# Kernel optimization log

Hardware: AMD Instinct MI355X
Metric: run time of the kernel (lower is better)

Reference implementation:

```python
import math
import jax, jax.numpy as jnp
from jax import lax

D_MODEL = 1024
BATCH = 1
SEQ = 16384
DEPTH = 2
DEC_BATCH = 8
DEC_SEQ = 4096

HEAD_DIM = 64
FNET_WIDTH = D_MODEL // 2
FNET_GROUPS = FNET_WIDTH // HEAD_DIM
RWKV_WIDTH = D_MODEL - FNET_WIDTH
RWKV_HEADS = RWKV_WIDTH // HEAD_DIM
DECAY_LORA = 64
ICLR_LORA = 64
GATE_LORA = 128
R_OFF = 0
K_OFF = RWKV_WIDTH
V_OFF = 2 * RWKV_WIDTH
WD_OFF = 3 * RWKV_WIDTH
AD_OFF = WD_OFF + 2 * DECAY_LORA
GD_OFF = AD_OFF + 2 * ICLR_LORA
RWKV_IN = GD_OFF + GATE_LORA
MIX0_IN = FNET_WIDTH + RWKV_IN
GN_EPS = 64e-5
DIFF_HEADS = D_MODEL // (2 * HEAD_DIM)
DIFF_QK_DIM = HEAD_DIM
DIFF_V_DIM = 2 * HEAD_DIM
DIFF_Q_WIDTH = DIFF_HEADS * 2 * DIFF_QK_DIM
DIFF_V_WIDTH = DIFF_HEADS * DIFF_V_DIM
ROPE_THETA = 10000.0
Q_BLOCK = 128
SUBLN_EPS = 1e-5
D_FF = (11 * D_MODEL) // 4
CONV_W = 3
NORM_EPS = 1e-6
N_EVEN = (DEPTH + 1) // 2
N_ODD = DEPTH // 2


def rms_norm(x, g, eps=NORM_EPS):
    xf = x.astype(jnp.float32)
    y = xf * lax.rsqrt(jnp.mean(xf * xf, axis=-1, keepdims=True) + eps)
    return (y * g.astype(jnp.float32)).astype(x.dtype)


def shift_prev(z):
    return jnp.pad(z[:, :-1], ((0, 0), (1, 0), (0, 0)))


def shift_next(z):
    return jnp.pad(z[:, 1:], ((0, 0), (0, 1), (0, 0)))


def rotary(x):
    s_len, dim = x.shape[1], x.shape[-1]
    half = dim // 2
    inv_freq = ROPE_THETA ** (-jnp.arange(half, dtype=jnp.float32) / half)
    ang = jnp.arange(s_len, dtype=jnp.float32)[:, None] * inv_freq[None, :]
    bshape = (1, s_len) + (1,) * (x.ndim - 3) + (half,)
    cos = jnp.cos(ang).reshape(bshape)
    sin = jnp.sin(ang).reshape(bshape)
    xf = x.astype(jnp.float32)
    x1, x2 = xf[..., :half], xf[..., half:]
    return jnp.concatenate([x1 * cos - x2 * sin, x2 * cos + x1 * sin], axis=-1).astype(x.dtype)


def to_heads(t):
    return t.reshape(t.shape[:-1] + (RWKV_HEADS, HEAD_DIM))


def wkv7_scan(r, decay, k, v, a, b):
    bsz, _, nh, n = r.shape

    def step(state, inp):
        r_t, w_t, k_t, v_t, a_t, b_t = inp
        sa = jnp.einsum('bhvk,bhk->bhv', state, a_t)
        state = (state * w_t[:, :, None, :] + sa[..., None] * b_t[:, :, None, :]
                 + v_t[..., None] * k_t[:, :, None, :])
        y = jnp.einsum('bhvk,bhk->bhv', state, r_t)
        return state, y

    xs = tuple(jnp.swapaxes(t, 0, 1) for t in (r, decay, k, v, a, b))
    s0 = jnp.zeros((bsz, nh, n, n), jnp.float32)
    _, y = lax.scan(step, s0, xs)
    return jnp.swapaxes(y, 0, 1)


def rwkv7_bidirectional(z, w0, w2, a0, a2, g2, k_k, k_a, r_k, lnx_g, lnx_b):
    bsz, s_len, _ = z.shape
    f32 = jnp.float32
    zf = z.astype(f32)
    r = zf[..., R_OFF:R_OFF + RWKV_WIDTH]
    k = zf[..., K_OFF:K_OFF + RWKV_WIDTH]
    v = zf[..., V_OFF:V_OFF + RWKV_WIDTH]
    wd = zf[..., WD_OFF:AD_OFF].reshape(bsz, s_len, 2, DECAY_LORA)
    ad = zf[..., AD_OFF:GD_OFF].reshape(bsz, s_len, 2, ICLR_LORA)
    gd = zf[..., GD_OFF:RWKV_IN]
    w_log = -jax.nn.softplus(-(w0.astype(f32) + jnp.einsum('bsdr,drc->bsdc', jnp.tanh(wd), w2.astype(f32)))) - 0.5
    decay = jnp.exp(-jnp.exp(w_log))
    iclr = jax.nn.sigmoid(a0.astype(f32) + jnp.einsum('bsdr,drc->bsdc', ad, a2.astype(f32)))
    gate = jax.nn.sigmoid(gd) @ g2.astype(f32)
    kk = to_heads(k * k_k.astype(f32))
    kk = kk / jnp.maximum(jnp.sqrt(jnp.sum(kk * kk, axis=-1, keepdims=True)), 1e-12)
    r_h, v_h = to_heads(r), to_heads(v)
    r_kf = r_k.astype(f32)
    y = jnp.zeros_like(r_h)
    bonus = jnp.zeros((bsz, s_len, RWKV_HEADS, 1), f32)
    for d in range(2):
        a_d = to_heads(iclr[:, :, d])
        k_d = to_heads(k * (1.0 + (iclr[:, :, d] - 1.0) * k_a.astype(f32)))
        ins = (r_h, to_heads(decay[:, :, d]), k_d, v_h, -kk, kk * a_d)
        if d == 1:
            ins = tuple(t[:, ::-1] for t in ins)
        y_d = wkv7_scan(*ins)
        if d == 1:
            y_d = y_d[:, ::-1]
        y = y + y_d
        bonus = bonus + jnp.sum(r_h * k_d * r_kf, axis=-1, keepdims=True)
    mu = jnp.mean(y, axis=-1, keepdims=True)
    var = jnp.mean(jnp.square(y - mu), axis=-1, keepdims=True)
    yn = ((y - mu) * lax.rsqrt(var + GN_EPS)).reshape(bsz, s_len, RWKV_WIDTH)
    yn = yn * lnx_g.astype(f32) + lnx_b.astype(f32)
    out = (yn + (bonus * v_h).reshape(bsz, s_len, RWKV_WIDTH)) * gate
    return out.astype(z.dtype)


def fourier_rwkv_mixer(h, w_in, mu_prev, mu_next, w0, w2, a0, a2, g2, k_k, k_a, r_k, lnx_g, lnx_b, w_out):
    bsz, s_len, _ = h.shape
    z = h @ w_in
    u = z[..., :FNET_WIDTH]
    zr = z[..., FNET_WIDTH:]
    zr = zr + mu_prev * (shift_prev(zr) - zr) + mu_next * (shift_next(zr) - zr)
    ug = u.astype(jnp.float32).reshape(bsz, s_len, FNET_GROUPS, HEAD_DIM)
    f = jnp.fft.fft2(ug, axes=(1, 3), norm='ortho').real
    f = f.reshape(bsz, s_len, FNET_WIDTH).astype(h.dtype)
    y_rwkv = rwkv7_bidirectional(zr, w0, w2, a0, a2, g2, k_k, k_a, r_k, lnx_g, lnx_b)
    return jnp.concatenate([f, y_rwkv], axis=-1) @ w_out


def diff_attention(h, w_qkv, lq1, lk1, lq2, lk2, subln_g, w_o, lambda_init):
    bsz, s_len, _ = h.shape
    f32 = jnp.float32
    qkv = h @ w_qkv
    q = qkv[..., :DIFF_Q_WIDTH].reshape(bsz, s_len, DIFF_HEADS, 2, DIFF_QK_DIM)
    k = qkv[..., DIFF_Q_WIDTH:2 * DIFF_Q_WIDTH].reshape(bsz, s_len, DIFF_HEADS, 2, DIFF_QK_DIM)
    v = qkv[..., 2 * DIFF_Q_WIDTH:].reshape(bsz, s_len, DIFF_HEADS, DIFF_V_DIM)
    q = rotary(q) * (DIFF_QK_DIM ** -0.5)
    k = rotary(k)
    lam = (jnp.exp(jnp.sum(lq1.astype(f32) * lk1.astype(f32)))
           - jnp.exp(jnp.sum(lq2.astype(f32) * lk2.astype(f32))) + lambda_init)
    n_blk = s_len // Q_BLOCK
    qb = jnp.moveaxis(q.reshape(bsz, n_blk, Q_BLOCK, DIFF_HEADS, 2, DIFF_QK_DIM), 1, 0)

    def block(q_blk):
        s = jnp.einsum('bqhcd,bkhcd->bhcqk', q_blk, k).astype(f32)
        p = jax.nn.softmax(s, axis=-1)
        attn = (p[:, :, 0] - lam * p[:, :, 1]).astype(v.dtype)
        return jnp.einsum('bhqk,bkhe->bqhe', attn, v)

    o = lax.map(block, qb)
    o = jnp.moveaxis(o, 0, 1).reshape(bsz, s_len, DIFF_HEADS, DIFF_V_DIM)
    o = rms_norm(o, subln_g, SUBLN_EPS) * (1.0 - lambda_init)
    return o.reshape(bsz, s_len, DIFF_V_WIDTH) @ w_o


def conv_ffn(h, w_up, conv_w, conv_b, w_down):
    u = h @ w_up
    u = conv_w[0] * shift_prev(u) + conv_w[1] * u + conv_w[2] * shift_next(u) + conv_b
    val, gate = u[..., :D_FF], u[..., D_FF:]
    return (jax.nn.gelu(gate, approximate=True) * val) @ w_down


def setup_inputs(seed: int = 0) -> dict:
    key = jax.random.key(seed)
    ks = iter(jax.random.split(key, 48))
    f32 = jnp.float32

    def nrm(shape, scale):
        return scale * jax.random.normal(next(ks), shape, f32)

    def gain(shape):
        return 1.0 + 0.05 * jax.random.normal(next(ks), shape, f32)

    return {
        'x_prompt': nrm((BATCH, SEQ, D_MODEL), 1.0),
        'x_sample': nrm((DEC_BATCH, DEC_SEQ, D_MODEL), 1.0),
        'mix0_norm_pre': gain((N_EVEN, D_MODEL)),
        'mix0_norm_post': gain((N_EVEN, D_MODEL)),
        'w_in0': nrm((N_EVEN, D_MODEL, MIX0_IN), D_MODEL ** -0.5),
        'mu_prev': jax.random.uniform(next(ks), (N_EVEN, RWKV_IN), f32, 0.0, 0.5),
        'mu_next': jax.random.uniform(next(ks), (N_EVEN, RWKV_IN), f32, 0.0, 0.5),
        'decay_w0': jax.random.uniform(next(ks), (N_EVEN, 2, RWKV_WIDTH), f32, -5.0, 1.0),
        'decay_w2': nrm((N_EVEN, 2, DECAY_LORA, RWKV_WIDTH), 0.5 * DECAY_LORA ** -0.5),
        'iclr_a0': nrm((N_EVEN, 2, RWKV_WIDTH), 0.1),
        'iclr_a2': nrm((N_EVEN, 2, ICLR_LORA, RWKV_WIDTH), 0.5 * ICLR_LORA ** -0.5),
        'gate_g2': nrm((N_EVEN, GATE_LORA, RWKV_WIDTH), GATE_LORA ** -0.5),
        'k_k': 0.85 + nrm((N_EVEN, RWKV_WIDTH), 0.05),
        'k_a': 1.0 + nrm((N_EVEN, RWKV_WIDTH), 0.05),
        'r_k': nrm((N_EVEN, RWKV_HEADS, HEAD_DIM), 0.1),
        'lnx_g': gain((N_EVEN, RWKV_WIDTH)),
        'lnx_b': nrm((N_EVEN, RWKV_WIDTH), 0.01),
        'w_out0': nrm((N_EVEN, D_MODEL, D_MODEL), D_MODEL ** -0.5),
        'mix1_norm_pre': gain((N_ODD, D_MODEL)),
        'mix1_norm_post': gain((N_ODD, D_MODEL)),
        'w_qkv1': nrm((N_ODD, D_MODEL, 2 * DIFF_Q_WIDTH + DIFF_V_WIDTH), D_MODEL ** -0.5),
        'lambda_q1': nrm((N_ODD, DIFF_QK_DIM), 0.1),
        'lambda_k1': nrm((N_ODD, DIFF_QK_DIM), 0.1),
        'lambda_q2': nrm((N_ODD, DIFF_QK_DIM), 0.1),
        'lambda_k2': nrm((N_ODD, DIFF_QK_DIM), 0.1),
        'subln_g': gain((N_ODD, DIFF_V_DIM)),
        'w_o1': nrm((N_ODD, DIFF_V_WIDTH, D_MODEL), DIFF_V_WIDTH ** -0.5),
        'ffn_norm_pre': gain((DEPTH, D_MODEL)),
        'ffn_norm_post': gain((DEPTH, D_MODEL)),
        'w_up': nrm((DEPTH, D_MODEL, 2 * D_FF), D_MODEL ** -0.5),
        'conv_w': nrm((DEPTH, CONV_W, 2 * D_FF), CONV_W ** -0.5),
        'conv_b': nrm((DEPTH, 2 * D_FF), 0.01),
        'w_down': nrm((DEPTH, D_FF, D_MODEL), D_FF ** -0.5),
    }


def reference(x_prompt, x_sample,
              mix0_norm_pre, mix0_norm_post, w_in0, mu_prev, mu_next, decay_w0, decay_w2,
              iclr_a0, iclr_a2, gate_g2, k_k, k_a, r_k, lnx_g, lnx_b, w_out0,
              mix1_norm_pre, mix1_norm_post, w_qkv1, lambda_q1, lambda_k1, lambda_q2, lambda_k2,
              subln_g, w_o1,
              ffn_norm_pre, ffn_norm_post, w_up, conv_w, conv_b, w_down):
    def trunk(x):
        for layer in range(DEPTH):
            if layer % 2 == 0:
                i = layer // 2
                h = rms_norm(x, mix0_norm_pre[i])
                h = fourier_rwkv_mixer(h, w_in0[i], mu_prev[i], mu_next[i], decay_w0[i], decay_w2[i],
                                       iclr_a0[i], iclr_a2[i], gate_g2[i], k_k[i], k_a[i], r_k[i],
                                       lnx_g[i], lnx_b[i], w_out0[i])
                x = x + rms_norm(h, mix0_norm_post[i])
            else:
                i = layer // 2
                lambda_init = 0.8 - 0.6 * math.exp(-0.3 * layer)
                h = rms_norm(x, mix1_norm_pre[i])
                h = diff_attention(h, w_qkv1[i], lambda_q1[i], lambda_k1[i], lambda_q2[i], lambda_k2[i],
                                   subln_g[i], w_o1[i], lambda_init)
                x = x + rms_norm(h, mix1_norm_post[i])
            h = rms_norm(x, ffn_norm_pre[layer])
            h = conv_ffn(h, w_up[layer], conv_w[layer], conv_b[layer], w_down[layer])
            x = x + rms_norm(h, ffn_norm_post[layer])
        return x

    y_prompt = trunk(x_prompt)
    y_sample = trunk(x_sample)
    return (y_prompt, y_sample)
```

## Files before the change

kernel.hip:

```cpp
#include <hip/hip_runtime.h>
#include <hip/hip_cooperative_groups.h>
#include <cstdio>
#include <cstdint>
namespace cg = cooperative_groups;

#define DI __device__ __forceinline__
#define LAS __attribute__((address_space(3)))
typedef unsigned short bf16_t;
typedef short bf16x8 __attribute__((ext_vector_type(8)));
typedef short s16x4 __attribute__((ext_vector_type(4)));
typedef float f32x2 __attribute__((ext_vector_type(2)));
typedef float f32x4 __attribute__((ext_vector_type(4)));
typedef float f32x16 __attribute__((ext_vector_type(16)));
typedef unsigned u32x2 __attribute__((ext_vector_type(2)));
typedef unsigned u32x4 __attribute__((ext_vector_type(4)));

constexpr int T = 49152, DM = 1024, TPR = 16384, SL = 4096;
constexpr int NIN = 2560;
constexpr int ZR = 1920, MIXIN = 2432;
constexpr int FF = 2816, NUP = 5632;
constexpr int NBLK = 256;
constexpr float LAMBDA_INIT = 0.35550906759f;

constexpr size_t MiB = 1u << 20;
constexpr size_t WS_WIN = 1 * MiB, WS_WG = 7 * MiB, WS_WOUT0 = 8 * MiB, WS_WUP = 10 * MiB, WS_WDN = 32 * MiB, WS_WQKV = 43 * MiB, WS_WO = 49 * MiB;
constexpr size_t WS_ROPE = 51 * MiB, WS_BONUS = 55 * MiB, WS_DFT = 58 * MiB, WS_HNRAW = 122 * MiB, WS_B = 220 * MiB, WS_END = 512 * MiB;
constexpr size_t WS_HN = WS_HNRAW + 256 * 2048;
constexpr size_t WS_RKV = WS_B, WS_LD = WS_B + 144 * MiB, WS_GATE = WS_B + 180 * MiB, WS_YC = WS_B + 228 * MiB;
constexpr size_t WS_RAWB = WS_B, WS_ACT = WS_B, WS_Q = WS_B, WS_K = WS_B + 96 * MiB, WS_V = WS_B + 192 * MiB;
constexpr size_t WS_ATMP = WS_DFT;
constexpr size_t DO_UTS = 0, DO_UTP = 64 * MiB, DO_YF = 0, DO_YB = 48 * MiB, DO_SC = 146 * MiB, DO_SS = 166 * MiB;

constexpr int LDS_BYTES = 148480;
#ifndef PHMASK
#define PHMASK 0xFFFF
#endif
#define PH(k) ((PHMASK >> (k)) & 1)
#ifndef DUPMASK
#define DUPMASK 0
#endif
#define REP(k) for (int rep_ = 0; rep_ < 1 + ((DUPMASK >> (k)) & 1); ++rep_)

struct Args { const float* in[33]; float* out; unsigned char* ws; };

DI unsigned cvtpk(float lo, float hi) { unsigned r; asm volatile("v_cvt_pk_bf16_f32 %0, %1, %2" : "=v"(r) : "v"(lo), "v"(hi)); return r; }
DI unsigned short f2bf(float f) { return (unsigned short)(cvtpk(f, f) & 0xffffu); }
DI float bf2f(unsigned h) { return __uint_as_float(h << 16); }
DI float bflo(unsigned w) { return __uint_as_float(w << 16); }
DI float bfhi(unsigned w) { return __uint_as_float(w & 0xffff0000u); }
DI float dppf(float v, const int ctrl) { return v; }
#define DPPF(v, ctrl) __builtin_bit_cast(float, __builtin_amdgcn_update_dpp(0, __builtin_bit_cast(int, (v)), (ctrl), 0xf, 0xf, true))
DI float red8(float v) { v += DPPF(v, 0xB1); v += DPPF(v, 0x4E); v += DPPF(v, 0x141); return v; }
DI float red16(float v) { v = red8(v); v += DPPF(v, 0x128); return v; }
DI float wave_sum(float v) {
#pragma unroll
    for (int o = 1; o < 64; o <<= 1) v += __shfl_xor(v, o);
    return v;
}
DI float sigmoidf_(float x) { return __builtin_amdgcn_rcpf(1.f + __expf(-x)); }
DI bool is_first(int t) { return t == 0 || (t >= TPR && (t & (SL - 1)) == 0); }
DI bool is_last(int t) { return t == TPR - 1 || (t >= TPR && (t & (SL - 1)) == SL - 1); }
DI int seq_pos(int t) { return t < TPR ? t : (t & (SL - 1)); }
DI const float* xin_row(const float* xp, const float* xs, int t) { return t < TPR ? xp + (size_t)t * DM : xs + (size_t)(t - TPR) * DM; }

namespace pg8 {
constexpr int BM = 256, BK = 64, HALF = 128, HTB = HALF * BK * 2, NXCD = 8, WGM = 8;
DI int lds_byte(int r, int c) { const int st = (r >> 4) * 2 + (c >> 5), rr = r & 15, cc = c & 31, ob = rr * 64 + cc * 2; return st * 1024 + (ob ^ (((ob >> 9) & 1) << 5)); }
DI void stage_rc(int b, int& R, int& C) { const int st = b / 1024, sb = b % 1024, swz = sb ^ (((sb >> 9) & 1) << 5); R = (st >> 1) * 16 + swz / 64; C = (st & 1) * 32 + (swz % 64) / 2; }
DI int perm32(int rho) { const int n = rho >> 4, i = rho & 15; return 8 * (i >> 2) + 4 * n + (i & 3); }

struct Unit { int pm, pn; };
struct Gemm { const bf16_t* A; const bf16_t* Bt; int K, lda, ldb; };

struct Sched {
    int nM, nN, nwg, G, c, tpb; size_t a_tstep, b_tstep, b_batch;
    DI void init(int nM_, int nN_, int G_, int c_, size_t a_tstep_, size_t b_tstep_, int tpb_, size_t b_batch_) {
        nM = nM_; nN = nN_; nwg = nM * nN; G = G_; c = c_; a_tstep = a_tstep_; b_tstep = b_tstep_; tpb = tpb_; b_batch = b_batch_; }
    DI bool next(int i, Unit& u) const {
        const long L = (long)i * G + c; if (L >= nwg) return false;
        int wgid = (int)L; { const int q = nwg / NXCD, r = nwg % NXCD, xcd = wgid % NXCD, off = wgid / NXCD; wgid = (xcd < r ? xcd * (q + 1) : r * (q + 1) + (xcd - r) * q) + off; }
        const int nig = WGM * nN, gid = wgid / nig, fm = gid * WGM, gsz = (nM - fm) < WGM ? (nM - fm) : WGM;
        u.pm = fm + ((wgid % nig) % gsz); u.pn = (wgid % nig) / gsz; return true;
    }
    DI size_t aoff(const Unit& u) const { return (size_t)(u.pm % tpb) * a_tstep; }
    DI size_t boff(const Unit& u) const { return (size_t)(u.pm / tpb) * b_batch + (size_t)u.pn * b_tstep; }
};
// ... 427 lines not shown
    }
    if (gpre) {
        float s = 0.f, t = 0.f;
#pragma unroll
        for (int j = 0; j < 4; ++j) { s += (va[j].x * va[j].x + va[j].y * va[j].y) + (va[j].z * va[j].z + va[j].w * va[j].w); t += (vb[j].x * vb[j].x + vb[j].y * vb[j].y) + (vb[j].z * vb[j].z + vb[j].w * vb[j].w); }
        const float rsa = rsqrtf(wave_sum(s) * (1.f / DM) + 1e-6f), rsb = rsqrtf(wave_sum(t) * (1.f / DM) + 1e-6f);
#pragma unroll
        for (int j = 0; j < 4; ++j) { const f32x4 g = *((const f32x4*)gpre + lane + 64 * j); const f32x4 ya = va[j] * rsa * g, yb = vb[j] * rsb * g;
            u32x2 w; w.x = cvtpk(ya.x, ya.y); w.y = cvtpk(ya.z, ya.w); *((u32x2*)hna + lane + 64 * j) = w;
            u32x2 w2; w2.x = cvtpk(yb.x, yb.y); w2.y = cvtpk(yb.z, yb.w); *((u32x2*)hnb + lane + 64 * j) = w2; }
    }
}

typedef const __attribute__((address_space(4))) Args* ArgsP;
DI ArgsP getargs() { unsigned long long kp = (unsigned long long)__builtin_amdgcn_kernarg_segment_ptr(); asm volatile("" : "+s"(kp)); return (ArgsP)kp; }
#define WSB (getargs()->ws)
#define DOB ((unsigned char*)getargs()->out)
#define x_prompt (getargs()->in[0])
#define x_sample (getargs()->in[1])
#define W_IN ((bf16_t*)(WSB + WS_WIN))
#define W_G ((bf16_t*)(WSB + WS_WG))
#define W_OUT0 ((bf16_t*)(WSB + WS_WOUT0))
#define W_UP ((bf16_t*)(WSB + WS_WUP))
#define W_DN ((bf16_t*)(WSB + WS_WDN))
#define W_QKV ((bf16_t*)(WSB + WS_WQKV))
#define W_O ((bf16_t*)(WSB + WS_WO))
#define ROPEC ((float*)(WSB + WS_ROPE))
#define ROPES (ROPEC + TPR * 32)
#define BONUS ((float*)(WSB + WS_BONUS))
#define DFTM ((bf16_t*)(WSB + WS_DFT))
#define HN ((bf16_t*)(WSB + WS_HN))
#define RKV ((bf16_t*)(WSB + WS_RKV))
#define LDB ((bf16_t*)(WSB + WS_LD))
#define GATE ((bf16_t*)(WSB + WS_GATE))
#define YC ((bf16_t*)(WSB + WS_YC))
#define RAWB ((bf16_t*)(WSB + WS_RAWB))
#define ACT ((bf16_t*)(WSB + WS_ACT))
#define QB ((bf16_t*)(WSB + WS_Q))
#define KB ((bf16_t*)(WSB + WS_K))
#define VB ((bf16_t*)(WSB + WS_V))
#define UTS ((bf16_t*)(DOB + DO_UTS))
#define UTP ((bf16_t*)(DOB + DO_UTP))
#define YF ((bf16_t*)(DOB + DO_YF))
#define YB ((bf16_t*)(DOB + DO_YB))
#define YCS ((bf16_t*)(WSB + 448 * MiB))
#define SSB ((bf16_t*)(DOB + DO_SS))

template <bool WITH_P, bool FROM_STATE, bool WITH_Y, bool STORE_E>
DI void scan_unit(LAS unsigned char* lds, const int sq, const int h, const int d, const int seg, const int nseg) {
    int tid_l = threadIdx.x; asm volatile("" : "+v"(tid_l)); const int tid = tid_l, lane = tid & 63, wave = __builtin_amdgcn_readfirstlane(tid >> 6);
    const int s0 = sq == 0 ? 0 : TPR + (sq - 1) * SL, len = sq == 0 ? TPR : SL, seglen = len / nseg, p0 = seg * seglen;
    const int u = sq * 16 + h * 2 + d;
    float* EST = (float*)(DOB + 96 * MiB); float* PST = (float*)(DOB + 128 * MiB);
    LAS float* Aa = (LAS float*)lds; LAS float* Bb = Aa + 4096; LAS float* Kd = Bb + 4096; LAS float* Rr = Kd + 4096; LAS float* Vv = Rr + 4096; LAS float* Wd = Vv + 4096;
    LAS float* WL = Wd + 4096; LAS float* AL = WL + 4096; LAS float* Yb = AL + 4096; LAS float* Sx = Yb; LAS float* We = Yb + 4096;
    const float* w0 = getargs()->in[7] + d * 512 + h * 64; const float* w2 = getargs()->in[8] + (size_t)d * 64 * 512 + h * 64;
    const float* a0 = getargs()->in[9] + d * 512 + h * 64; const float* a2 = getargs()->in[10] + (size_t)d * 64 * 512 + h * 64;
    const float* kkp = getargs()->in[12] + h * 64; const float* kap = getargs()->in[13] + h * 64; const float* rkp = getargs()->in[14] + h * 64;
    bf16_t* YD = d ? YB : YF; float* BON = BONUS + (size_t)d * T * 8;
    const int mt0 = 2 * (wave & 1), ntile = wave >> 1;
    bf16x8 bw[2], ba[2];
#pragma unroll
    for (int ks = 0; ks < 2; ++ks) { float fw[8], fa[8];
#pragma unroll
        for (int j = 0; j < 8; ++j) { const int k = ks * 32 + (lane >> 4) * 8 + j; fw[j] = w2[(size_t)k * 512 + ntile * 16 + (lane & 15)]; fa[j] = a2[(size_t)k * 512 + ntile * 16 + (lane & 15)]; }
        u32x4 pw = {cvtpk(fw[0], fw[1]), cvtpk(fw[2], fw[3]), cvtpk(fw[4], fw[5]), cvtpk(fw[6], fw[7])}; bw[ks] = __builtin_bit_cast(bf16x8, pw);
        u32x4 pa = {cvtpk(fa[0], fa[1]), cvtpk(fa[2], fa[3]), cvtpk(fa[4], fa[5]), cvtpk(fa[6], fa[7])}; ba[ks] = __builtin_bit_cast(bf16x8, pa); }
    const int pi = tid >> 3, pc = (tid & 7) * 8;
    f32x4 w0v[2], a0v[2], kkv[2], kav[2], rkv[2];
#pragma unroll
    for (int hh = 0; hh < 2; ++hh) { w0v[hh] = *(const f32x4*)(w0 + pc + 4 * hh); a0v[hh] = *(const f32x4*)(a0 + pc + 4 * hh); kkv[hh] = *(const f32x4*)(kkp + pc + 4 * hh);
        kav[hh] = *(const f32x4*)(kap + pc + 4 * hh); rkv[hh] = *(const f32x4*)(rkp + pc + 4 * hh); }
    const int rl = lane >> 3, cgp = lane & 7, row = 8 * wave + rl;
    float st[8], sp[8];
#pragma unroll
    for (int j = 0; j < 8; ++j) { st[j] = 0.f; sp[j] = (8 * cgp + j == row) ? 1.f : 0.f; }
    if (FROM_STATE) {
        const float* e0 = EST + ((size_t)(u * 8 + 0) * 64 + row) * 64 + 8 * cgp;
#pragma unroll
        for (int j = 0; j < 8; ++j) st[j] = e0[j];
        for (int i = 1; i < seg; ++i) {
#pragma unroll
            for (int j = 0; j < 8; ++j) Sx[row * 64 + 8 * cgp + j] = st[j];
            __syncthreads();
            const float* ei = EST + ((size_t)(u * 8 + i) * 64 + row) * 64 + 8 * cgp; const float* pp = PST + (size_t)(u * 8 + i) * 4096 + 8 * cgp;
            float ac[8];
#pragma unroll
            for (int j = 0; j < 8; ++j) ac[j] = ei[j];
            for (int k = 0; k < 64; ++k) { const float sk = Sx[row * 64 + k]; const f32x4 q0 = *(const f32x4*)(pp + k * 64), q1 = *(const f32x4*)(pp + k * 64 + 4);
#pragma unroll
                for (int j = 0; j < 4; ++j) { ac[j] += sk * q0[j]; ac[4 + j] += sk * q1[j]; } }
#pragma unroll
            for (int j = 0; j < 8; ++j) st[j] = ac[j];
            __syncthreads();
        }
    }
    f32x2 st2[4], sp2[4];
#pragma unroll
    for (int j = 0; j < 4; ++j) { st2[j] = (f32x2){st[2 * j], st[2 * j + 1]}; sp2[j] = (f32x2){sp[2 * j], sp[2 * j + 1]}; }
    const int nch = seglen / 64;
    u32x4 pr, pk_, pv; bf16x8 fa_w[2][2], fa_a[2][2];
#define SCAN_TOK(c, i) (d ? (s0 + len - 1 - (p0 + (c) * 64 + (i))) : (s0 + p0 + (c) * 64 + (i)))
#define SCAN_LOAD(c) do { const int t_ = SCAN_TOK(c, pi); const bf16_t* rp = RKV + (size_t)t_ * 1536 + h * 64 + pc; \
    pr = *(const u32x4*)rp; pk_ = *(const u32x4*)(rp + 512); pv = *(const u32x4*)(rp + 1024); \
    _Pragma("unroll") for (int mm = 0; mm < 2; ++mm) { const int ta_ = SCAN_TOK(c, (mt0 + mm) * 16 + (lane & 15)); const bf16_t* lp = LDB + (size_t)ta_ * 384 + d * 64 + (lane >> 4) * 8; \
        fa_w[mm][0] = *(const bf16x8*)lp; fa_w[mm][1] = *(const bf16x8*)(lp + 32); fa_a[mm][0] = *(const bf16x8*)(lp + 128); fa_a[mm][1] = *(const bf16x8*)(lp + 160); } } while (0)
    SCAN_LOAD(0);
    for (int c = 0; c < nch; ++c) {
#pragma unroll
        for (int mm = 0; mm < 2; ++mm) { f32x4 cw_ = {0.f, 0.f, 0.f, 0.f}, ca_ = {0.f, 0.f, 0.f, 0.f};
          cw_ = __builtin_amdgcn_mfma_f32_16x16x32_bf16(fa_w[mm][0], bw[0], cw_, 0, 0, 0); cw_ = __builtin_amdgcn_mfma_f32_16x16x32_bf16(fa_w[mm][1], bw[1], cw_, 0, 0, 0);
          ca_ = __builtin_amdgcn_mfma_f32_16x16x32_bf16(fa_a[mm][0], ba[0], ca_, 0, 0, 0); ca_ = __builtin_amdgcn_mfma_f32_16x16x32_bf16(fa_a[mm][1], ba[1], ca_, 0, 0, 0);
#pragma unroll
          for (int j = 0; j < 4; ++j) { const int rr = (mt0 + mm) * 16 + (lane >> 4) * 4 + j, cc = ntile * 16 + (lane & 15); WL[rr * 64 + cc] = cw_[j]; AL[rr * 64 + cc] = ca_[j]; } }
        __syncthreads();
        f32x4 r4[2], v4[2], kd4[2], a4[2], b4[2];
        { const unsigned prw[4] = {pr.x, pr.y, pr.z, pr.w}, pkw[4] = {pk_.x, pk_.y, pk_.z, pk_.w}, pvw[4] = {pv.x, pv.y, pv.z, pv.w};
          f32x4 ic[2], kk4[2]; float ss = 0.f, bp = 0.f;
#pragma unroll
          for (int hh = 0; hh < 2; ++hh) { const f32x4 wl = *(const LAS f32x4*)(WL + pi * 64 + pc + 4 * hh), al = *(const LAS f32x4*)(AL + pi * 64 + pc + 4 * hh);
              r4[hh] = (f32x4){bflo(prw[2 * hh]), bfhi(prw[2 * hh]), bflo(prw[2 * hh + 1]), bfhi(prw[2 * hh + 1])};
              const f32x4 k4 = {bflo(pkw[2 * hh]), bfhi(pkw[2 * hh]), bflo(pkw[2 * hh + 1]), bfhi(pkw[2 * hh + 1])};
              v4[hh] = (f32x4){bflo(pvw[2 * hh]), bfhi(pvw[2 * hh]), bflo(pvw[2 * hh + 1]), bfhi(pvw[2 * hh + 1])};
              f32x4 lw;
#pragma unroll
              for (int e = 0; e < 4; ++e) { const float sg = sigmoidf_(w0v[hh][e] + wl[e]); lw[e] = -0.6065306597126334f * sg; ic[hh][e] = sigmoidf_(a0v[hh][e] + al[e]);
                  kk4[hh][e] = k4[e] * kkv[hh][e]; ss += kk4[hh][e] * kk4[hh][e]; kd4[hh][e] = k4[e] * (1.f + (ic[hh][e] - 1.f) * kav[hh][e]); bp += r4[hh][e] * kd4[hh][e] * rkv[hh][e]; }
              *(LAS f32x4*)(Wd + pi * 64 + pc + 4 * hh) = lw; }
          ss = red8(ss); bp = red8(bp);
          const float inv = 1.f / fmaxf(sqrtf(ss), 1e-12f);
#pragma unroll
          for (int hh = 0; hh < 2; ++hh)
#pragma unroll
              for (int e = 0; e < 4; ++e) { const float kn = kk4[hh][e] * inv; a4[hh][e] = -kn; b4[hh][e] = kn * ic[hh][e]; }
          if ((tid & 7) == 0) BON[(size_t)SCAN_TOK(c, pi) * 8 + h] = bp; }
        __syncthreads();
        if (tid < 64) { float vals[64];
#pragma unroll
            for (int t = 0; t < 64; ++t) vals[t] = Wd[t * 64 + tid];
            float acc_ = 0.f;
#pragma unroll
            for (int t = 0; t < 64; ++t) { acc_ += vals[t]; Wd[t * 64 + tid] = acc_; } }
        __syncthreads();
#pragma unroll
        for (int hh = 0; hh < 2; ++hh) { const f32x4 Lt = *(const LAS f32x4*)(Wd + pi * 64 + pc + 4 * hh); f32x4 Lp = {0.f, 0.f, 0.f, 0.f}; if (pi > 0) Lp = *(const LAS f32x4*)(Wd + (pi - 1) * 64 + pc + 4 * hh);
          f32x4 at, bt, kt, rt, et;
#pragma unroll
          for (int e = 0; e < 4; ++e) { const float ep = __expf(Lp[e]); et[e] = __expf(Lt[e]); const float eti = __builtin_amdgcn_rcpf(et[e]);
              at[e] = a4[hh][e] * ep; bt[e] = b4[hh][e] * eti; kt[e] = kd4[hh][e] * eti; rt[e] = r4[hh][e] * et[e]; }
          *(LAS f32x4*)(Aa + pi * 64 + pc + 4 * hh) = at; *(LAS f32x4*)(Bb + pi * 64 + pc + 4 * hh) = bt;
          *(LAS f32x4*)(Kd + pi * 64 + pc + 4 * hh) = kt; *(LAS f32x4*)(Rr + pi * 64 + pc + 4 * hh) = rt; *(LAS f32x4*)(Vv + pi * 64 + pc + 4 * hh) = v4[hh];
          if (pi == 63) *(LAS f32x4*)(We + pc + 4 * hh) = et; }
        __syncthreads();
        if (c + 1 < nch) SCAN_LOAD(c + 1);
        float ykq = 0.f;
#pragma unroll 1
        for (int q = 0; q < 32; ++q) {
#pragma unroll
        for (int ii = 0; ii < 2; ++ii) { const int i = 2 * q + ii;
            const f32x4 a_0 = *(const LAS f32x4*)(Aa + i * 64 + 8 * cgp), a_1 = *(const LAS f32x4*)(Aa + i * 64 + 8 * cgp + 4);
            const f32x4 b_0 = *(const LAS f32x4*)(Bb + i * 64 + 8 * cgp), b_1 = *(const LAS f32x4*)(Bb + i * 64 + 8 * cgp + 4);
            const f32x4 k_0 = *(const LAS f32x4*)(Kd + i * 64 + 8 * cgp), k_1 = *(const LAS f32x4*)(Kd + i * 64 + 8 * cgp + 4);
            const f32x4 r_0 = *(const LAS f32x4*)(Rr + i * 64 + 8 * cgp), r_1 = *(const LAS f32x4*)(Rr + i * 64 + 8 * cgp + 4);
            const float vv = Vv[i * 64 + row];
#define LO2(v) __builtin_shufflevector(v, v, 0, 1)
#define HI2(v) __builtin_shufflevector(v, v, 2, 3)
            const f32x2 a2_[4] = {LO2(a_0), HI2(a_0), LO2(a_1), HI2(a_1)}, b2_[4] = {LO2(b_0), HI2(b_0), LO2(b_1), HI2(b_1)};
            const f32x2 k2_[4] = {LO2(k_0), HI2(k_0), LO2(k_1), HI2(k_1)}, r2_[4] = {LO2(r_0), HI2(r_0), LO2(r_1), HI2(r_1)};
            f32x2 sa2 = st2[0] * a2_[0]; sa2 = st2[1] * a2_[1] + sa2; sa2 = st2[2] * a2_[2] + sa2; sa2 = st2[3] * a2_[3] + sa2;
            const float sa = red8(sa2.x + sa2.y);
            const f32x2 sab = {sa, sa}, vvb = {vv, vv};
#pragma unroll
            for (int j = 0; j < 4; ++j) { st2[j] = vvb * k2_[j] + st2[j]; st2[j] = sab * b2_[j] + st2[j]; }
            if (WITH_P) {
                f32x2 pa2 = sp2[0] * a2_[0]; pa2 = sp2[1] * a2_[1] + pa2; pa2 = sp2[2] * a2_[2] + pa2; pa2 = sp2[3] * a2_[3] + pa2;
                const float pa = red8(pa2.x + pa2.y); const f32x2 pab = {pa, pa};
#pragma unroll
                for (int j = 0; j < 4; ++j) sp2[j] = pab * b2_[j] + sp2[j];
            }
            if (WITH_Y) {
            f32x2 y2 = st2[0] * r2_[0]; y2 = st2[1] * r2_[1] + y2; y2 = st2[2] * r2_[2] + y2; y2 = st2[3] * r2_[3] + y2;
            const float y = red8(y2.x + y2.y);
            if (cgp == (i & 7)) ykq = y; }
        }
        if (WITH_Y) { if ((q & 3) == 3) Yb[(8 * (q >> 2) + cgp) * 64 + row] = ykq; } }
        { const f32x4 we0 = *(const LAS f32x4*)(We + 8 * cgp), we1 = *(const LAS f32x4*)(We + 8 * cgp + 4);
          const f32x2 we2[4] = {LO2(we0), HI2(we0), LO2(we1), HI2(we1)};
#pragma unroll
          for (int j = 0; j < 4; ++j) { st2[j] = st2[j] * we2[j]; if (WITH_P) sp2[j] = sp2[j] * we2[j]; } }
        if (WITH_Y) {
            __syncthreads();
            { const f32x4 y0 = *(const LAS f32x4*)(Yb + pi * 64 + pc), y1 = *(const LAS f32x4*)(Yb + pi * 64 + pc + 4);
              u32x4 w; w.x = cvtpk(y0[0], y0[1]); w.y = cvtpk(y0[2], y0[3]); w.z = cvtpk(y1[0], y1[1]); w.w = cvtpk(y1[2], y1[3]);
              *(u32x4*)(YD + (size_t)SCAN_TOK(c, pi) * 512 + h * 64 + pc) = w; }
        }
    }
#undef SCAN_TOK
#undef SCAN_LOAD
    if (STORE_E) {
        float* eo = EST + ((size_t)(u * 8 + seg) * 64 + row) * 64 + 8 * cgp;
        *(f32x4*)eo = (f32x4){st2[0].x, st2[0].y, st2[1].x, st2[1].y}; *(f32x4*)(eo + 4) = (f32x4){st2[2].x, st2[2].y, st2[3].x, st2[3].y};
    }
    if (WITH_P) {
        float* po = PST + ((size_t)(u * 8 + seg) * 64 + row) * 64 + 8 * cgp;
        *(f32x4*)po = (f32x4){sp2[0].x, sp2[0].y, sp2[1].x, sp2[1].y}; *(f32x4*)(po + 4) = (f32x4){sp2[2].x, sp2[2].y, sp2[3].x, sp2[3].y};
    }
}

#define XB_TMO      128
#define XB_XCNT(j)  (256  + 64 * (j))
#define XB_XSUB(j)  (1280 + 64 * (j))
#define XB_XGEN(j)  (2304 + 64 * (j))
#define XB_TOP      3328
#define XB_TOPGEN   3392
#define XCD_BAR_WORDS 3456
#define XB_SPIN_CAP (1u << 23)
DI unsigned xb_ld(unsigned* p)              { return __hip_atomic_load(p, __ATOMIC_RELAXED, __HIP_MEMORY_SCOPE_AGENT); }
DI unsigned xb_add(unsigned* p, unsigned v) { return __hip_atomic_fetch_add(p, v, __ATOMIC_RELAXED, __HIP_MEMORY_SCOPE_AGENT); }
DI unsigned xb_xcc_id() { return (unsigned)__builtin_amdgcn_s_getreg((3 << 11) | 20) & 0xFu; }
#define XB_SPIN(cond, bar) do { unsigned _sp = 0; while (cond) { __builtin_amdgcn_s_sleep(1); \
    if ((++_sp & 255u) == 0u) { if (xb_ld(&(bar)[XB_TMO])) break; if (_sp > XB_SPIN_CAP) { atomicAdd(&(bar)[XB_TMO], 1u); break; } } } } while (0)
DI void xcd_barrier_complete(unsigned* bar, unsigned x, unsigned& nloc, unsigned& nx) {
    const unsigned G = gridDim.x;
    unsigned sum, cnt, mine, sp = 0u;
    for (;;) {
        sum = 0u; cnt = 0u; mine = 0u;
#pragma unroll
        for (unsigned j = 0; j < 16; ++j) { const unsigned c = xb_ld(&bar[XB_XCNT(j)]); sum += c; cnt += (c > 0u) ? 1u : 0u; mine = (j == x) ? c : mine; }
        if (sum == G) break;
        __builtin_amdgcn_s_sleep(1);
        if ((++sp & 255u) == 0u) { if (xb_ld(&bar[XB_TMO])) break; if (sp > XB_SPIN_CAP) { atomicAdd(&bar[XB_TMO], 1u); break; } }
    }
    nloc = mine > 0u ? mine : 1u; nx = cnt > 0u ? cnt : 1u;
}
DI void xcd_barrier(unsigned* bar, const unsigned x, volatile LAS unsigned* st) {
    asm volatile("s_waitcnt vmcnt(0)" ::: "memory");
    __syncthreads();
    if (threadIdx.x == 0) {
        __builtin_amdgcn_s_waitcnt(0);
        unsigned nloc = st[0], nx = st[1];
        if (nloc == 0u) { xcd_barrier_complete(bar, x, nloc, nx); st[0] = nloc; st[1] = nx; }
        const unsigned old = xb_add(&bar[XB_XSUB(x)], 1u);
        const unsigned gen = old / nloc;
        if (old + 1u == (gen + 1u) * nloc) {
            __builtin_amdgcn_fence(__ATOMIC_RELEASE, "agent");
            asm volatile("s_waitcnt vmcnt(0)" ::: "memory");
            const unsigned og = xb_add(&bar[XB_TOP], 1u);
// ... 254 lines not shown
```

Measured before the change: 7.618 ms.

## Shrink RWKV scan chunk to 32 tokens and interleave two-step reductions

The RWKV-7 scan now processes 32-token chunks instead of 64. Each thread handles 4 channels of a 32-row chunk, so the MFMA LoRA work is halved per wave and the LDS buffers are halved. In the inner recurrence loop, the loads for two steps are hoisted and the DPP cross-lane reductions of the state, propagator and output dot products are interleaved, so their latencies overlap rather than running serially. The cost is twice as many chunks, each with four barriers, and a shorter cumulative-decay span per chunk, which may change numeric stability slightly.

Result: no change. 7.589 ms (-0.4%).

```diff
diff --git a/kernel.hip b/kernel.hip
--- a/kernel.hip
+++ b/kernel.hip
@@ -31,7 +31,7 @@
 constexpr size_t WS_ATMP = WS_DFT;
 constexpr size_t DO_UTS = 0, DO_UTP = 64 * MiB, DO_YF = 0, DO_YB = 48 * MiB, DO_SC = 146 * MiB, DO_SS = 166 * MiB;
 
-constexpr int LDS_BYTES = 148480;
+constexpr int LDS_BYTES = 147456;
 #ifndef PHMASK
 #define PHMASK 0xFFFF
 #endif
@@ -565,13 +565,13 @@
     const int s0 = sq == 0 ? 0 : TPR + (sq - 1) * SL, len = sq == 0 ? TPR : SL, seglen = len / nseg, p0 = seg * seglen;
     const int u = sq * 16 + h * 2 + d;
     float* EST = (float*)(DOB + 96 * MiB); float* PST = (float*)(DOB + 128 * MiB);
-    LAS float* Aa = (LAS float*)lds; LAS float* Bb = Aa + 4096; LAS float* Kd = Bb + 4096; LAS float* Rr = Kd + 4096; LAS float* Vv = Rr + 4096; LAS float* Wd = Vv + 4096;
-    LAS float* WL = Wd + 4096; LAS float* AL = WL + 4096; LAS float* Yb = AL + 4096; LAS float* Sx = Yb; LAS float* We = Yb + 4096;
+    LAS float* Wd = (LAS float*)lds; LAS float* Aa = Wd + 2048; LAS float* Bb = Aa + 2048; LAS float* Kd = Bb + 2048; LAS float* Rr = Kd + 2048; LAS float* Vv = Rr + 2048;
+    LAS float* WL = Vv + 2048; LAS float* AL = WL + 2048; LAS float* Yb = AL + 2048; LAS float* Sx = Yb + 2048;
     const float* w0 = getargs()->in[7] + d * 512 + h * 64; const float* w2 = getargs()->in[8] + (size_t)d * 64 * 512 + h * 64;
     const float* a0 = getargs()->in[9] + d * 512 + h * 64; const float* a2 = getargs()->in[10] + (size_t)d * 64 * 512 + h * 64;
     const float* kkp = getargs()->in[12] + h * 64; const float* kap = getargs()->in[13] + h * 64; const float* rkp = getargs()->in[14] + h * 64;
     bf16_t* YD = d ? YB : YF; float* BON = BONUS + (size_t)d * T * 8;
-    const int mt0 = 2 * (wave & 1), ntile = wave >> 1;
+    const int mt = wave & 1, ntile = wave >> 1;
     bf16x8 bw[2], ba[2];
 #pragma unroll
     for (int ks = 0; ks < 2; ++ks) { float fw[8], fa[8];
@@ -579,11 +579,8 @@
         for (int j = 0; j < 8; ++j) { const int k = ks * 32 + (lane >> 4) * 8 + j; fw[j] = w2[(size_t)k * 512 + ntile * 16 + (lane & 15)]; fa[j] = a2[(size_t)k * 512 + ntile * 16 + (lane & 15)]; }
         u32x4 pw = {cvtpk(fw[0], fw[1]), cvtpk(fw[2], fw[3]), cvtpk(fw[4], fw[5]), cvtpk(fw[6], fw[7])}; bw[ks] = __builtin_bit_cast(bf16x8, pw);
         u32x4 pa = {cvtpk(fa[0], fa[1]), cvtpk(fa[2], fa[3]), cvtpk(fa[4], fa[5]), cvtpk(fa[6], fa[7])}; ba[ks] = __builtin_bit_cast(bf16x8, pa); }
-    const int pi = tid >> 3, pc = (tid & 7) * 8;
-    f32x4 w0v[2], a0v[2], kkv[2], kav[2], rkv[2];
-#pragma unroll
-    for (int hh = 0; hh < 2; ++hh) { w0v[hh] = *(const f32x4*)(w0 + pc + 4 * hh); a0v[hh] = *(const f32x4*)(a0 + pc + 4 * hh); kkv[hh] = *(const f32x4*)(kkp + pc + 4 * hh);
-        kav[hh] = *(const f32x4*)(kap + pc + 4 * hh); rkv[hh] = *(const f32x4*)(rkp + pc + 4 * hh); }
+    const int pi = tid >> 4, pc = (tid & 15) * 4;
+    const f32x4 w0v = *(const f32x4*)(w0 + pc), a0v = *(const f32x4*)(a0 + pc), kkv = *(const f32x4*)(kkp + pc), kav = *(const f32x4*)(kap + pc), rkv = *(const f32x4*)(rkp + pc);
     const int rl = lane >> 3, cgp = lane & 7, row = 8 * wave + rl;
     float st[8], sp[8];
 #pragma unroll
@@ -611,101 +608,103 @@
     f32x2 st2[4], sp2[4];
 #pragma unroll
     for (int j = 0; j < 4; ++j) { st2[j] = (f32x2){st[2 * j], st[2 * j + 1]}; sp2[j] = (f32x2){sp[2 * j], sp[2 * j + 1]}; }
-    const int nch = seglen / 64;
-    u32x4 pr, pk_, pv; bf16x8 fa_w[2][2], fa_a[2][2];
-#define SCAN_TOK(c, i) (d ? (s0 + len - 1 - (p0 + (c) * 64 + (i))) : (s0 + p0 + (c) * 64 + (i)))
+    const int nch = seglen / 32;
+    u32x2 pr, pk_, pv; bf16x8 fa_w[2], fa_a[2];
+#define SCAN_TOK(c, i) (d ? (s0 + len - 1 - (p0 + (c) * 32 + (i))) : (s0 + p0 + (c) * 32 + (i)))
 #define SCAN_LOAD(c) do { const int t_ = SCAN_TOK(c, pi); const bf16_t* rp = RKV + (size_t)t_ * 1536 + h * 64 + pc; \
-    pr = *(const u32x4*)rp; pk_ = *(const u32x4*)(rp + 512); pv = *(const u32x4*)(rp + 1024); \
-    _Pragma("unroll") for (int mm = 0; mm < 2; ++mm) { const int ta_ = SCAN_TOK(c, (mt0 + mm) * 16 + (lane & 15)); const bf16_t* lp = LDB + (size_t)ta_ * 384 + d * 64 + (lane >> 4) * 8; \
-        fa_w[mm][0] = *(const bf16x8*)lp; fa_w[mm][1] = *(const bf16x8*)(lp + 32); fa_a[mm][0] = *(const bf16x8*)(lp + 128); fa_a[mm][1] = *(const bf16x8*)(lp + 160); } } while (0)
+    pr = *(const u32x2*)rp; pk_ = *(const u32x2*)(rp + 512); pv = *(const u32x2*)(rp + 1024); \
+    const int ta_ = SCAN_TOK(c, mt * 16 + (lane & 15)); const bf16_t* lp = LDB + (size_t)ta_ * 384 + d * 64 + (lane >> 4) * 8; \
+    fa_w[0] = *(const bf16x8*)lp; fa_w[1] = *(const bf16x8*)(lp + 32); fa_a[0] = *(const bf16x8*)(lp + 128); fa_a[1] = *(const bf16x8*)(lp + 160); } while (0)
     SCAN_LOAD(0);
     for (int c = 0; c < nch; ++c) {
-#pragma unroll
-        for (int mm = 0; mm < 2; ++mm) { f32x4 cw_ = {0.f, 0.f, 0.f, 0.f}, ca_ = {0.f, 0.f, 0.f, 0.f};
-          cw_ = __builtin_amdgcn_mfma_f32_16x16x32_bf16(fa_w[mm][0], bw[0], cw_, 0, 0, 0); cw_ = __builtin_amdgcn_mfma_f32_16x16x32_bf16(fa_w[mm][1], bw[1], cw_, 0, 0, 0);
-          ca_ = __builtin_amdgcn_mfma_f32_16x16x32_bf16(fa_a[mm][0], ba[0], ca_, 0, 0, 0); ca_ = __builtin_amdgcn_mfma_f32_16x16x32_bf16(fa_a[mm][1], ba[1], ca_, 0, 0, 0);
-#pragma unroll
-          for (int j = 0; j < 4; ++j) { const int rr = (mt0 + mm) * 16 + (lane >> 4) * 4 + j, cc = ntile * 16 + (lane & 15); WL[rr * 64 + cc] = cw_[j]; AL[rr * 64 + cc] = ca_[j]; } }
+        { f32x4 cw_ = {0.f, 0.f, 0.f, 0.f}, ca_ = {0.f, 0.f, 0.f, 0.f};
+          cw_ = __builtin_amdgcn_mfma_f32_16x16x32_bf16(fa_w[0], bw[0], cw_, 0, 0, 0); cw_ = __builtin_amdgcn_mfma_f32_16x16x32_bf16(fa_w[1], bw[1], cw_, 0, 0, 0);
+          ca_ = __builtin_amdgcn_mfma_f32_16x16x32_bf16(fa_a[0], ba[0], ca_, 0, 0, 0); ca_ = __builtin_amdgcn_mfma_f32_16x16x32_bf16(fa_a[1], ba[1], ca_, 0, 0, 0);
+#pragma unroll
+          for (int j = 0; j < 4; ++j) { const int rr = mt * 16 + (lane >> 4) * 4 + j, cc = ntile * 16 + (lane & 15); WL[rr * 64 + cc] = cw_[j]; AL[rr * 64 + cc] = ca_[j]; } }
         __syncthreads();
-        f32x4 r4[2], v4[2], kd4[2], a4[2], b4[2];
-        { const unsigned prw[4] = {pr.x, pr.y, pr.z, pr.w}, pkw[4] = {pk_.x, pk_.y, pk_.z, pk_.w}, pvw[4] = {pv.x, pv.y, pv.z, pv.w};
-          f32x4 ic[2], kk4[2]; float ss = 0.f, bp = 0.f;
-#pragma unroll
-          for (int hh = 0; hh < 2; ++hh) { const f32x4 wl = *(const LAS f32x4*)(WL + pi * 64 + pc + 4 * hh), al = *(const LAS f32x4*)(AL + pi * 64 + pc + 4 * hh);
-              r4[hh] = (f32x4){bflo(prw[2 * hh]), bfhi(prw[2 * hh]), bflo(prw[2 * hh + 1]), bfhi(prw[2 * hh + 1])};
-              const f32x4 k4 = {bflo(pkw[2 * hh]), bfhi(pkw[2 * hh]), bflo(pkw[2 * hh + 1]), bfhi(pkw[2 * hh + 1])};
-              v4[hh] = (f32x4){bflo(pvw[2 * hh]), bfhi(pvw[2 * hh]), bflo(pvw[2 * hh + 1]), bfhi(pvw[2 * hh + 1])};
-              f32x4 lw;
-#pragma unroll
-              for (int e = 0; e < 4; ++e) { const float sg = sigmoidf_(w0v[hh][e] + wl[e]); lw[e] = -0.6065306597126334f * sg; ic[hh][e] = sigmoidf_(a0v[hh][e] + al[e]);
-                  kk4[hh][e] = k4[e] * kkv[hh][e]; ss += kk4[hh][e] * kk4[hh][e]; kd4[hh][e] = k4[e] * (1.f + (ic[hh][e] - 1.f) * kav[hh][e]); bp += r4[hh][e] * kd4[hh][e] * rkv[hh][e]; }
-              *(LAS f32x4*)(Wd + pi * 64 + pc + 4 * hh) = lw; }
-          ss = red8(ss); bp = red8(bp);
+        f32x4 r4, v4, kd4, a4, b4;
+        { const f32x4 wl = *(const LAS f32x4*)(WL + pi * 64 + pc), al = *(const LAS f32x4*)(AL + pi * 64 + pc);
+          r4 = (f32x4){bflo(pr.x), bfhi(pr.x), bflo(pr.y), bfhi(pr.y)}; const f32x4 k4 = {bflo(pk_.x), bfhi(pk_.x), bflo(pk_.y), bfhi(pk_.y)}; v4 = (f32x4){bflo(pv.x), bfhi(pv.x), bflo(pv.y), bfhi(pv.y)};
+          f32x4 lw, ic, kk4;
+          float ss = 0.f, bp = 0.f;
+#pragma unroll
+          for (int e = 0; e < 4; ++e) { const float sg = sigmoidf_(w0v[e] + wl[e]); lw[e] = -0.6065306597126334f * sg; ic[e] = sigmoidf_(a0v[e] + al[e]);
+              kk4[e] = k4[e] * kkv[e]; ss += kk4[e] * kk4[e]; kd4[e] = k4[e] * (1.f + (ic[e] - 1.f) * kav[e]); bp += r4[e] * kd4[e] * rkv[e]; }
+          ss = red16(ss); bp = red16(bp);
           const float inv = 1.f / fmaxf(sqrtf(ss), 1e-12f);
 #pragma unroll
-          for (int hh = 0; hh < 2; ++hh)
-#pragma unroll
-              for (int e = 0; e < 4; ++e) { const float kn = kk4[hh][e] * inv; a4[hh][e] = -kn; b4[hh][e] = kn * ic[hh][e]; }
-          if ((tid & 7) == 0) BON[(size_t)SCAN_TOK(c, pi) * 8 + h] = bp; }
+          for (int e = 0; e < 4; ++e) { const float kn = kk4[e] * inv; a4[e] = -kn; b4[e] = kn * ic[e]; }
+          *(LAS f32x4*)(Wd + pi * 64 + pc) = lw;
+          if ((tid & 15) == 0) BON[(size_t)SCAN_TOK(c, pi) * 8 + h] = bp; }
         __syncthreads();
-        if (tid < 64) { float vals[64];
-#pragma unroll
-            for (int t = 0; t < 64; ++t) vals[t] = Wd[t * 64 + tid];
+        if (tid < 64) { float vals[32];
+#pragma unroll
+            for (int t = 0; t < 32; ++t) vals[t] = Wd[t * 64 + tid];
             float acc_ = 0.f;
 #pragma unroll
-            for (int t = 0; t < 64; ++t) { acc_ += vals[t]; Wd[t * 64 + tid] = acc_; } }
+            for (int t = 0; t < 32; ++t) { acc_ += vals[t]; Wd[t * 64 + tid] = acc_; } }
         __syncthreads();
-#pragma unroll
-        for (int hh = 0; hh < 2; ++hh) { const f32x4 Lt = *(const LAS f32x4*)(Wd + pi * 64 + pc + 4 * hh); f32x4 Lp = {0.f, 0.f, 0.f, 0.f}; if (pi > 0) Lp = *(const LAS f32x4*)(Wd + (pi - 1) * 64 + pc + 4 * hh);
+        { const f32x4 Lt = *(const LAS f32x4*)(Wd + pi * 64 + pc); f32x4 Lp = {0.f, 0.f, 0.f, 0.f}; if (pi > 0) Lp = *(const LAS f32x4*)(Wd + (pi - 1) * 64 + pc);
           f32x4 at, bt, kt, rt, et;
 #pragma unroll
           for (int e = 0; e < 4; ++e) { const float ep = __expf(Lp[e]); et[e] = __expf(Lt[e]); const float eti = __builtin_amdgcn_rcpf(et[e]);
-              at[e] = a4[hh][e] * ep; bt[e] = b4[hh][e] * eti; kt[e] = kd4[hh][e] * eti; rt[e] = r4[hh][e] * et[e]; }
-          *(LAS f32x4*)(Aa + pi * 64 + pc + 4 * hh) = at; *(LAS f32x4*)(Bb + pi * 64 + pc + 4 * hh) = bt;
-          *(LAS f32x4*)(Kd + pi * 64 + pc + 4 * hh) = kt; *(LAS f32x4*)(Rr + pi * 64 + pc + 4 * hh) = rt; *(LAS f32x4*)(Vv + pi * 64 + pc + 4 * hh) = v4[hh];
-          if (pi == 63) *(LAS f32x4*)(We + pc + 4 * hh) = et; }
+              at[e] = a4[e] * ep; bt[e] = b4[e] * eti; kt[e] = kd4[e] * eti; rt[e] = r4[e] * et[e]; }
+          *(LAS f32x4*)(Aa + pi * 64 + pc) = at; *(LAS f32x4*)(Bb + pi * 64 + pc) = bt;
+          *(LAS f32x4*)(Kd + pi * 64 + pc) = kt; *(LAS f32x4*)(Rr + pi * 64 + pc) = rt; *(LAS f32x4*)(Vv + pi * 64 + pc) = v4;
+          if (pi == 31) *(LAS f32x4*)(Sx + pc) = et; }
         __syncthreads();
         if (c + 1 < nch) SCAN_LOAD(c + 1);
         float ykq = 0.f;
-#pragma unroll 1
-        for (int q = 0; q < 32; ++q) {
-#pragma unroll
-        for (int ii = 0; ii < 2; ++ii) { const int i = 2 * q + ii;
-            const f32x4 a_0 = *(const LAS f32x4*)(Aa + i * 64 + 8 * cgp), a_1 = *(const LAS f32x4*)(Aa + i * 64 + 8 * cgp + 4);
-            const f32x4 b_0 = *(const LAS f32x4*)(Bb + i * 64 + 8 * cgp), b_1 = *(const LAS f32x4*)(Bb + i * 64 + 8 * cgp + 4);
-            const f32x4 k_0 = *(const LAS f32x4*)(Kd + i * 64 + 8 * cgp), k_1 = *(const LAS f32x4*)(Kd + i * 64 + 8 * cgp + 4);
-            const f32x4 r_0 = *(const LAS f32x4*)(Rr + i * 64 + 8 * cgp), r_1 = *(const LAS f32x4*)(Rr + i * 64 + 8 * cgp + 4);
-            const float vv = Vv[i * 64 + row];
 #define LO2(v) __builtin_shufflevector(v, v, 0, 1)
 #define HI2(v) __builtin_shufflevector(v, v, 2, 3)
-            const f32x2 a2_[4] = {LO2(a_0), HI2(a_0), LO2(a_1), HI2(a_1)}, b2_[4] = {LO2(b_0), HI2(b_0), LO2(b_1), HI2(b_1)};
-            const f32x2 k2_[4] = {LO2(k_0), HI2(k_0), LO2(k_1), HI2(k_1)}, r2_[4] = {LO2(r_0), HI2(r_0), LO2(r_1), HI2(r_1)};
-            f32x2 sa2 = st2[0] * a2_[0]; sa2 = st2[1] * a2_[1] + sa2; sa2 = st2[2] * a2_[2] + sa2; sa2 = st2[3] * a2_[3] + sa2;
-            const float sa = red8(sa2.x + sa2.y);
-            const f32x2 sab = {sa, sa}, vvb = {vv, vv};
-#pragma unroll
-            for (int j = 0; j < 4; ++j) { st2[j] = vvb * k2_[j] + st2[j]; st2[j] = sab * b2_[j] + st2[j]; }
-            if (WITH_P) {
-                f32x2 pa2 = sp2[0] * a2_[0]; pa2 = sp2[1] * a2_[1] + pa2; pa2 = sp2[2] * a2_[2] + pa2; pa2 = sp2[3] * a2_[3] + pa2;
-                const float pa = red8(pa2.x + pa2.y); const f32x2 pab = {pa, pa};
-#pragma unroll
-                for (int j = 0; j < 4; ++j) sp2[j] = pab * b2_[j] + sp2[j];
-            }
-            if (WITH_Y) {
-            f32x2 y2 = st2[0] * r2_[0]; y2 = st2[1] * r2_[1] + y2; y2 = st2[2] * r2_[2] + y2; y2 = st2[3] * r2_[3] + y2;
-            const float y = red8(y2.x + y2.y);
-            if (cgp == (i & 7)) ykq = y; }
+#define RED3(x, z) do { x += DPPF(x, 0xB1); z += DPPF(z, 0xB1); x += DPPF(x, 0x4E); z += DPPF(z, 0x4E); x += DPPF(x, 0x141); z += DPPF(z, 0x141); } while (0)
+#pragma unroll 1
+        for (int q = 0; q < 16; ++q) {
+            f32x2 a2_[2][4], b2_[2][4], k2_[2][4], r2_[2][4]; float vvs[2];
+#pragma unroll
+            for (int ii = 0; ii < 2; ++ii) { const int i = 2 * q + ii;
+                const f32x4 a_0 = *(const LAS f32x4*)(Aa + i * 64 + 8 * cgp), a_1 = *(const LAS f32x4*)(Aa + i * 64 + 8 * cgp + 4);
+                const f32x4 b_0 = *(const LAS f32x4*)(Bb + i * 64 + 8 * cgp), b_1 = *(const LAS f32x4*)(Bb + i * 64 + 8 * cgp + 4);
+                const f32x4 k_0 = *(const LAS f32x4*)(Kd + i * 64 + 8 * cgp), k_1 = *(const LAS f32x4*)(Kd + i * 64 + 8 * cgp + 4);
+                const f32x4 r_0 = *(const LAS f32x4*)(Rr + i * 64 + 8 * cgp), r_1 = *(const LAS f32x4*)(Rr + i * 64 + 8 * cgp + 4);
+                vvs[ii] = Vv[i * 64 + row];
+                a2_[ii][0] = LO2(a_0); a2_[ii][1] = HI2(a_0); a2_[ii][2] = LO2(a_1); a2_[ii][3] = HI2(a_1);
+                b2_[ii][0] = LO2(b_0); b2_[ii][1] = HI2(b_0); b2_[ii][2] = LO2(b_1); b2_[ii][3] = HI2(b_1);
+                k2_[ii][0] = LO2(k_0); k2_[ii][1] = HI2(k_0); k2_[ii][2] = LO2(k_1); k2_[ii][3] = HI2(k_1);
+                r2_[ii][0] = LO2(r_0); r2_[ii][1] = HI2(r_0); r2_[ii][2] = LO2(r_1); r2_[ii][3] = HI2(r_1); }
+            f32x2 s2 = st2[0] * a2_[0][0], p2 = sp2[0] * a2_[0][0];
+#pragma unroll
+            for (int j = 1; j < 4; ++j) { s2 = st2[j] * a2_[0][j] + s2; if (WITH_P) p2 = sp2[j] * a2_[0][j] + p2; }
+            float sa = s2.x + s2.y, pa = p2.x + p2.y;
+            RED3(sa, pa);
+            { const f32x2 sab = {sa, sa}, vvb = {vvs[0], vvs[0]}, pab = {pa, pa};
+#pragma unroll
+              for (int j = 0; j < 4; ++j) { st2[j] = vvb * k2_[0][j] + st2[j]; st2[j] = sab * b2_[0][j] + st2[j]; if (WITH_P) sp2[j] = pab * b2_[0][j] + sp2[j]; } }
+            f32x2 y2 = st2[0] * r2_[0][0]; s2 = st2[0] * a2_[1][0]; p2 = sp2[0] * a2_[1][0];
+#pragma unroll
+            for (int j = 1; j < 4; ++j) { if (WITH_Y) y2 = st2[j] * r2_[0][j] + y2; s2 = st2[j] * a2_[1][j] + s2; if (WITH_P) p2 = sp2[j] * a2_[1][j] + p2; }
+            float y0 = y2.x + y2.y; sa = s2.x + s2.y; pa = p2.x + p2.y;
+            RED3(sa, pa);
+            if (WITH_Y) { y0 += DPPF(y0, 0xB1); y0 += DPPF(y0, 0x4E); y0 += DPPF(y0, 0x141); if (cgp == ((2 * q) & 7)) ykq = y0; }
+            { const f32x2 sab = {sa, sa}, vvb = {vvs[1], vvs[1]}, pab = {pa, pa};
+#pragma unroll
+              for (int j = 0; j < 4; ++j) { st2[j] = vvb * k2_[1][j] + st2[j]; st2[j] = sab * b2_[1][j] + st2[j]; if (WITH_P) sp2[j] = pab * b2_[1][j] + sp2[j]; } }
+            if (WITH_Y) { f32x2 z2 = st2[0] * r2_[1][0];
+#pragma unroll
+                for (int j = 1; j < 4; ++j) z2 = st2[j] * r2_[1][j] + z2;
+                float y1 = z2.x + z2.y; y1 += DPPF(y1, 0xB1); y1 += DPPF(y1, 0x4E); y1 += DPPF(y1, 0x141);
+                if (cgp == ((2 * q + 1) & 7)) ykq = y1;
+                if ((q & 3) == 3) Yb[(8 * (q >> 2) + cgp) * 64 + row] = ykq; }
         }
-        if (WITH_Y) { if ((q & 3) == 3) Yb[(8 * (q >> 2) + cgp) * 64 + row] = ykq; } }
-        { const f32x4 we0 = *(const LAS f32x4*)(We + 8 * cgp), we1 = *(const LAS f32x4*)(We + 8 * cgp + 4);
+        { const f32x4 we0 = *(const LAS f32x4*)(Sx + 8 * cgp), we1 = *(const LAS f32x4*)(Sx + 8 * cgp + 4);
           const f32x2 we2[4] = {LO2(we0), HI2(we0), LO2(we1), HI2(we1)};
 #pragma unroll
           for (int j = 0; j < 4; ++j) { st2[j] = st2[j] * we2[j]; if (WITH_P) sp2[j] = sp2[j] * we2[j]; } }
         if (WITH_Y) {
             __syncthreads();
-            { const f32x4 y0 = *(const LAS f32x4*)(Yb + pi * 64 + pc), y1 = *(const LAS f32x4*)(Yb + pi * 64 + pc + 4);
-              u32x4 w; w.x = cvtpk(y0[0], y0[1]); w.y = cvtpk(y0[2], y0[3]); w.z = cvtpk(y1[0], y1[1]); w.w = cvtpk(y1[2], y1[3]);
-              *(u32x4*)(YD + (size_t)SCAN_TOK(c, pi) * 512 + h * 64 + pc) = w; }
+            { const f32x4 y4 = *(const LAS f32x4*)(Yb + pi * 64 + pc); u32x2 w; w.x = cvtpk(y4[0], y4[1]); w.y = cvtpk(y4[2], y4[3]);
+              *(u32x2*)(YD + (size_t)SCAN_TOK(c, pi) * 512 + h * 64 + pc) = w; }
         }
     }
 #undef SCAN_TOK
```
